# Kernel optimization log

Measured on AMD Instinct MI355X. Metric: run time of the kernel, lower is better.

## Reference

```python
"""YOCO-style hybrid decoder trunk: differential-attention self-decoder layers followed by
sliding-window GQA (with attention sinks) cross-decoder layers that all read ONE shared K/V.

Every layer is a Conformer-style macaron: x += 1/2 SwiGLU(RMSNorm(x)); x += mixer(RMSNorm(x));
x += 1/2 SwiGLU(RMSNorm(x)). Partial rotary (theta 500000, first quarter of every head dim).

Inputs:  x (BATCH, SEQ, D_MODEL) float32, positions (BATCH, SEQ) int32, plus parameters.
Output:  (BATCH, SEQ, D_MODEL) float32 (after the final RMSNorm).
"""
import math
import jax, jax.numpy as jnp
from jax import lax

D_MODEL = 1024
BATCH = 8
SEQ = 8192
DEPTH = 4

N_A_LAYERS = DEPTH // 2
N_B_LAYERS = DEPTH - N_A_LAYERS

DIFF_HEADS = 8
DIFF_SUB_DIM = D_MODEL // (2 * DIFF_HEADS)
DIFF_V_DIM = 2 * DIFF_SUB_DIM

SWA_Q_HEADS = 16
SWA_KV_HEADS = 2
SWA_HEAD_DIM = D_MODEL // SWA_Q_HEADS
SWA_GROUP = SWA_Q_HEADS // SWA_KV_HEADS
SWA_KV_WIDTH = SWA_KV_HEADS * SWA_HEAD_DIM
WINDOW = 128
BLOCK = 128

D_FF = 2816

ROPE_THETA = 500000.0
ROT_DIM = SWA_HEAD_DIM // 4

NORM_EPS = 1e-5


def rms_norm(x, g):
    xf = x.astype(jnp.float32)
    y = xf * lax.rsqrt(jnp.mean(xf * xf, axis=-1, keepdims=True) + NORM_EPS)
    return (y * g.astype(jnp.float32)).astype(x.dtype)


def rope_tables(positions):
    inv_freq = ROPE_THETA ** (-jnp.arange(0, ROT_DIM, 2, dtype=jnp.float32) / ROT_DIM)
    ang = positions.astype(jnp.float32)[..., None] * inv_freq
    return jnp.cos(ang), jnp.sin(ang)


def apply_partial_rope(x, cos, sin):
    half = cos.shape[-1]
    rot = 2 * half
    bshape = cos.shape[:2] + (1,) * (x.ndim - 3) + (half,)
    c = cos.reshape(bshape).astype(x.dtype)
    s = sin.reshape(bshape).astype(x.dtype)
    x1 = x[..., :half]
    x2 = x[..., half:rot]
    return jnp.concatenate([x1 * c - x2 * s, x2 * c + x1 * s, x[..., rot:]], axis=-1)


def swiglu(x, w_gate, w_up, w_down):
    return (jax.nn.silu(x @ w_gate) * (x @ w_up)) @ w_down


def diff_attention(u, w_qkv, w_o, lq1, lk1, lq2, lk2, g_sub, cos, sin, lambda_init):
    """Causal differential attention over all positions, swept in BLOCK-query blocks."""
    B, S, _ = u.shape
    nblk = S // BLOCK
    qkv = u @ w_qkv
    q, k, v = jnp.split(qkv, [D_MODEL, 2 * D_MODEL], axis=-1)
    q = apply_partial_rope(q.reshape(B, S, DIFF_HEADS, 2, DIFF_SUB_DIM), cos, sin)
    k = apply_partial_rope(k.reshape(B, S, DIFF_HEADS, 2, DIFF_SUB_DIM), cos, sin)
    v = v.reshape(B, S, DIFF_HEADS, DIFF_V_DIM)
    f32 = jnp.float32
    lam = (jnp.exp(jnp.sum(lq1.astype(f32) * lk1.astype(f32)))
           - jnp.exp(jnp.sum(lq2.astype(f32) * lk2.astype(f32))) + lambda_init)
    scale = DIFF_SUB_DIM ** -0.5
    q_blocks = q.reshape(B, nblk, BLOCK, DIFF_HEADS, 2, DIFF_SUB_DIM).transpose(1, 0, 2, 3, 4, 5)
    key_idx = jnp.arange(S)

    def one_block(args):
        q_blk, blk = args
        s = jnp.einsum('bqhcd,bkhcd->bhcqk', q_blk, k).astype(f32) * scale
        q_idx = blk * BLOCK + jnp.arange(BLOCK)
        causal = key_idx[None, :] <= q_idx[:, None]
        p = jax.nn.softmax(jnp.where(causal, s, -jnp.inf), axis=-1)
        a = p[:, :, 0] - lam * p[:, :, 1]
        return jnp.einsum('bhqk,bkhe->bqhe', a.astype(v.dtype), v)

    o = lax.map(one_block, (q_blocks, jnp.arange(nblk)))
    o = o.transpose(1, 0, 2, 3, 4).reshape(B, S, DIFF_HEADS, DIFF_V_DIM)
    o = rms_norm(o, g_sub) * (1.0 - lambda_init)
    return o.reshape(B, S, D_MODEL) @ w_o


def banded(t):
    B, S = t.shape[:2]
    tb = t.reshape(B, S // BLOCK, BLOCK, SWA_KV_HEADS, SWA_HEAD_DIM)
    prev = jnp.concatenate([jnp.zeros_like(tb[:, :1]), tb[:, :-1]], axis=1)
    return jnp.concatenate([prev, tb], axis=2)


def shared_kv(h, g_kv, w_k, b_k, w_v, b_v, cos, sin):
    """The one K/V (rotary applied to K) read by every mixer-B layer."""
    B, S, _ = h.shape
    u = rms_norm(h, g_kv)
    k = apply_partial_rope((u @ w_k + b_k).reshape(B, S, SWA_KV_HEADS, SWA_HEAD_DIM), cos, sin)
    v = (u @ w_v + b_v).reshape(B, S, SWA_KV_HEADS, SWA_HEAD_DIM)
    return banded(k), banded(v)


def band_mask(nblk):
    i = jnp.arange(BLOCK)[:, None]
    j = jnp.arange(2 * BLOCK)[None, :]
    dist = i + BLOCK - j
    in_win = (dist >= 0) & (dist < WINDOW)
    has_prev = (jnp.arange(nblk) > 0)[:, None, None]
    return in_win[None] & (has_prev | (j >= BLOCK)[None])


def swa_sink_attention(u, w_q, b_q, sinks, w_o, b_o, k_band, v_band, cos, sin):
    """Causal sliding-window GQA with a learned per-head sink logit in the softmax denominator."""
    B, S, _ = u.shape
    nblk = S // BLOCK
    q = apply_partial_rope((u @ w_q + b_q).reshape(B, S, SWA_Q_HEADS, SWA_HEAD_DIM), cos, sin)
    q = q.reshape(B, nblk, BLOCK, SWA_KV_HEADS, SWA_GROUP, SWA_HEAD_DIM)
    f32 = jnp.float32
    s = jnp.einsum('bnqhgd,bnkhd->bnhgqk', q, k_band).astype(f32) * (SWA_HEAD_DIM ** -0.5)
    mask = band_mask(nblk)[None, :, None, None]
    s = jnp.where(mask, s, -jnp.inf)
    sink = sinks.astype(f32).reshape(1, 1, SWA_KV_HEADS, SWA_GROUP, 1, 1)
    m = jnp.maximum(jnp.max(s, axis=-1, keepdims=True), sink)
    p = jnp.exp(s - m)
    p = p / (jnp.sum(p, axis=-1, keepdims=True) + jnp.exp(sink - m))
    o = jnp.einsum('bnhgqk,bnkhd->bnqhgd', p.astype(v_band.dtype), v_band)
    return o.reshape(B, S, D_MODEL) @ w_o + b_o


def setup_inputs(seed: int = 0) -> dict:
    key = jax.random.key(seed)
    ks = iter(jax.random.split(key, 40))
    f32 = jnp.float32

    def dense(shape, fan_in):
        return jax.random.normal(next(ks), shape, f32) * (fan_in ** -0.5)

    def gain(shape):
        return 1.0 + 0.02 * jax.random.normal(next(ks), shape, f32)

    def small(shape, s):
        return s * jax.random.normal(next(ks), shape, f32)

    x = jax.random.normal(next(ks), (BATCH, SEQ, D_MODEL), f32)
    offsets = jax.random.randint(next(ks), (BATCH, 1), 0, 4096, dtype=jnp.int32)
    positions = jnp.arange(SEQ, dtype=jnp.int32)[None, :] + offsets
    return {
        "x": x,
        "positions": positions,
        "ln_ffn1": gain((DEPTH, D_MODEL)),
        "ffn1_w_gate": dense((DEPTH, D_MODEL, D_FF), D_MODEL),
        "ffn1_w_up": dense((DEPTH, D_MODEL, D_FF), D_MODEL),
        "ffn1_w_down": dense((DEPTH, D_FF, D_MODEL), D_FF),
        "ln_mix": gain((DEPTH, D_MODEL)),
        "ln_ffn2": gain((DEPTH, D_MODEL)),
        "ffn2_w_gate": dense((DEPTH, D_MODEL, D_FF), D_MODEL),
        "ffn2_w_up": dense((DEPTH, D_MODEL, D_FF), D_MODEL),
        "ffn2_w_down": dense((DEPTH, D_FF, D_MODEL), D_FF),
        "a_w_qkv": dense((N_A_LAYERS, D_MODEL, 3 * D_MODEL), D_MODEL),
        "a_w_o": dense((N_A_LAYERS, D_MODEL, D_MODEL), D_MODEL),
        "a_lambda_q1": small((N_A_LAYERS, DIFF_SUB_DIM), 0.1),
        "a_lambda_k1": small((N_A_LAYERS, DIFF_SUB_DIM), 0.1),
        "a_lambda_q2": small((N_A_LAYERS, DIFF_SUB_DIM), 0.1),
        "a_lambda_k2": small((N_A_LAYERS, DIFF_SUB_DIM), 0.1),
        "a_subln": gain((N_A_LAYERS, DIFF_V_DIM)),
        "b_w_q": dense((N_B_LAYERS, D_MODEL, D_MODEL), D_MODEL),
        "b_b_q": small((N_B_LAYERS, D_MODEL), 0.02),
        "b_sinks": small((N_B_LAYERS, SWA_Q_HEADS), 0.5),
        "b_w_o": dense((N_B_LAYERS, D_MODEL, D_MODEL), D_MODEL),
        "b_b_o": small((N_B_LAYERS, D_MODEL), 0.02),
        "kv_norm": gain((D_MODEL,)),
        "kv_w_k": dense((D_MODEL, SWA_KV_WIDTH), D_MODEL),
        "kv_b_k": small((SWA_KV_WIDTH,), 0.02),
        "kv_w_v": dense((D_MODEL, SWA_KV_WIDTH), D_MODEL),
        "kv_b_v": small((SWA_KV_WIDTH,), 0.02),
        "final_norm": gain((D_MODEL,)),
    }


def reference(x, positions, ln_ffn1, ffn1_w_gate, ffn1_w_up, ffn1_w_down, ln_mix, ln_ffn2,
              ffn2_w_gate, ffn2_w_up, ffn2_w_down, a_w_qkv, a_w_o, a_lambda_q1, a_lambda_k1,
              a_lambda_q2, a_lambda_k2, a_subln, b_w_q, b_b_q, b_sinks, b_w_o, b_b_o,
              kv_norm, kv_w_k, kv_b_k, kv_w_v, kv_b_v, final_norm):
    cos, sin = rope_tables(positions)
    h = x
    k_band = None
    v_band = None
    for layer in range(DEPTH):
        h = h + 0.5 * swiglu(rms_norm(h, ln_ffn1[layer]), ffn1_w_gate[layer],
                             ffn1_w_up[layer], ffn1_w_down[layer])
        u = rms_norm(h, ln_mix[layer])
        if layer < N_A_LAYERS:
            a = layer
            lambda_init = 0.8 - 0.6 * math.exp(-0.3 * layer)
            h = h + diff_attention(u, a_w_qkv[a], a_w_o[a], a_lambda_q1[a], a_lambda_k1[a],
                                   a_lambda_q2[a], a_lambda_k2[a], a_subln[a], cos, sin,
                                   lambda_init)
        else:
            b = layer - N_A_LAYERS
            h = h + swa_sink_attention(u, b_w_q[b], b_b_q[b], b_sinks[b], b_w_o[b], b_b_o[b],
                                       k_band, v_band, cos, sin)
        h = h + 0.5 * swiglu(rms_norm(h, ln_ffn2[layer]), ffn2_w_gate[layer],
                             ffn2_w_up[layer], ffn2_w_down[layer])
        if layer == N_A_LAYERS - 1:
            k_band, v_band = shared_kv(h, kv_norm, kv_w_k, kv_b_k, kv_w_v, kv_b_v, cos, sin)
    return rms_norm(h, final_norm)
```

## Files before the change

kernel.hip:

```cpp
#include <hip/hip_runtime.h>
#include <cstdio>
#include <cstdint>
namespace pg8 {
#define PG8_LAS __attribute__((address_space(3)))
typedef unsigned short bf16_t;
typedef short bf16x8 __attribute__((ext_vector_type(8)));
typedef float f32x4 __attribute__((ext_vector_type(4)));
typedef unsigned u32x4 __attribute__((ext_vector_type(4)));
constexpr int BM = 256, BK = 64, HALF = 128, HTB = HALF * BK * 2  , STAGE_BYTES = 8 * HTB, NXCD = 8, WGM = 8;

__host__ __device__ __forceinline__ int lds_byte(int r, int c) { const int st = (r >> 4) * 2 + (c >> 5), rr = r & 15, cc = c & 31, ob = rr * 64 + cc * 2; return st * 1024 + (ob ^ (((ob >> 9) & 1) << 5)); }
__host__ __device__ __forceinline__ void stage_rc(int b, int& R, int& C) { const int st = b / 1024, sb = b % 1024, swz = sb ^ (((sb >> 9) & 1) << 5); R = (st >> 1) * 16 + swz / 64; C = (st & 1) * 32 + (swz % 64) / 2; }
__host__ __device__ __forceinline__ int perm32(int rho) { const int n = rho >> 4, i = rho & 15; return 8 * (i >> 2) + 4 * n + (i & 3); }

struct Unit { int pm, pn; };
struct Gemm { const bf16_t* A; const bf16_t* Bt; int M, N, K; int w0; };

struct StaticOrder {
    int nM, nN, nwg, G, c;
    __host__ __device__ void init(int M, int N, int G_, int c_) { nM = M / BM; nN = N / BM; nwg = nM * nN; G = G_; c = c_; }
    __host__ __device__ bool next(int i, Unit& u) const {
        const long L = (long)i * G + c; if (L >= nwg) return false;
        int wgid = (int)L; { const int q = nwg / NXCD, r = nwg % NXCD, xcd = wgid % NXCD, off = wgid / NXCD; wgid = (xcd < r ? xcd * (q + 1) : r * (q + 1) + (xcd - r) * q) + off; }
        const int nig = WGM * nN, gid = wgid / nig, fm = gid * WGM, gsz = (nM - fm) < WGM ? (nM - fm) : WGM;
        u.pm = fm + ((wgid % nig) % gsz); u.pn = (wgid % nig) / gsz; return true;
    }
    __device__ __forceinline__ void a_ready(const Unit&) const {}
    __device__ __forceinline__ void done(const Unit&) const {}
};

__device__ __forceinline__ unsigned cvt_pk_bf16(float lo, float hi) { unsigned r; asm volatile("v_cvt_pk_bf16_f32 %0, %1, %2" : "=v"(r) : "v"(lo), "v"(hi)); return r; }
typedef float f32x2 __attribute__((ext_vector_type(2)));
__device__ __forceinline__ float shflx(float v, int m, int lane) { return __builtin_bit_cast(float, __builtin_amdgcn_ds_bpermute((lane ^ m) << 2, __builtin_bit_cast(int, v))); }
__device__ __forceinline__ void row_rs8(const float* ssp, int row0, int fr, int fq, float (&rsv)[8]) {
    f32x4 q[8];
#pragma unroll
    for (int i = 0; i < 8; ++i) q[i] = *((const f32x4*)(ssp + (size_t)(row0 + (i >> 2) * HALF + (i & 3) * 16) * 16) + fq);
#pragma unroll
    for (int i = 0; i < 8; ++i) asm volatile("" : "+v"(q[i]));
#pragma unroll
    for (int i = 0; i < 8; ++i) { float s = (q[i][0] + q[i][1]) + (q[i][2] + q[i][3]); s += shflx(s, 16, fr + 16 * fq); s += shflx(s, 32, fr + 16 * fq); rsv[i] = __builtin_amdgcn_rsqf(s * (1.0f / 1024.0f) + 1e-5f); }
}
typedef float f32x2 __attribute__((ext_vector_type(2))); typedef __bf16 bf16x2v __attribute__((ext_vector_type(2)));
__device__ __forceinline__ unsigned cvtpk(f32x2 v) { return __builtin_bit_cast(unsigned, __builtin_convertvector(v, bf16x2v)); }
__device__ __forceinline__ f32x2 swiglu_pk(f32x2 g, f32x2 u, float c1, float c2) {
    const f32x2 a = g * c1; f32x2 e; e.x = __builtin_amdgcn_exp2f(a.x); e.y = __builtin_amdgcn_exp2f(a.y);
    const f32x2 d = e + 1.0f; f32x2 r; r.x = __builtin_amdgcn_rcpf(d.x); r.y = __builtin_amdgcn_rcpf(d.y);
    return ((g * u) * c2) * r;
}
struct EpiSwiGLU {
    static constexpr bool PERM = true, AFTER_DRAIN = false; static constexpr int NST = 8;
    bf16_t* O; int ldc; const float* ssp;
    __device__ __forceinline__ void prefetch(const Unit&, PG8_LAS unsigned char*, int, int) const {}
    __device__ __forceinline__ void operator()(const f32x4 (&acc)[2][2][4][2], const Unit& u, int wr, int wc, int fr, int fq) const {
        const int row0 = u.pm * BM + wr * 64 + fr, col0 = u.pn * HALF + wc * 32 + 8 * fq;
        float rsv[8]; row_rs8(ssp, row0, fr, fq, rsv);
#pragma unroll
        for (int ai = 0; ai < 2; ++ai)
#pragma unroll
            for (int m = 0; m < 4; ++m) {
                const int row = row0 + ai * HALF + m * 16; const float rs = rsv[ai * 4 + m], c1 = -1.4426950408889634f * rs, c2 = rs * rs;
                u32x4 w;
#pragma unroll
                for (int n = 0; n < 2; ++n) {
                    const f32x4 g = acc[ai][0][m][n], up = acc[ai][1][m][n];
                    const f32x2 lo = swiglu_pk((f32x2){g[0], g[1]}, (f32x2){up[0], up[1]}, c1, c2), hi = swiglu_pk((f32x2){g[2], g[3]}, (f32x2){up[2], up[3]}, c1, c2);
                    w[2 * n] = cvtpk(lo); w[2 * n + 1] = cvtpk(hi);
                }
                *(u32x4*)(O + (size_t)row * ldc + col0) = w;
            }
    }
};
__device__ __forceinline__ float bf_lo(unsigned w) { return __builtin_bit_cast(float, w << 16); }
__device__ __forceinline__ float bf_hi(unsigned w) { return __builtin_bit_cast(float, w & 0xffff0000u); }
// ... 3 lines not shown
    __device__ __forceinline__ void prefetch(const Unit& u, PG8_LAS unsigned char* lds, int tid, int wid) const {
#pragma unroll
        for (int j = 0; j < 2; ++j) { const int L = tid * 2 + j, row = L >> 2, seg = L & 3;
            __builtin_amdgcn_global_load_lds((const unsigned*)(hb + (size_t)(u.pm * BM + row) * 1024 + u.pn * BM + seg * 64), (PG8_LAS unsigned*)(lds + STAGE_BYTES + 1024 + wid * 512 + j * 256), 4, 0, 0); }
    }
    __device__ __forceinline__ void operator()(const f32x4 (&acc)[2][2][4][2], const Unit& u, int wr, int wc, int fr, int fq) const {
        const int row0 = u.pm * BM + wr * 64 + fr, col0 = u.pn * BM + wc * 32 + 8 * fq;
        f32x4 bv[2][2];
#pragma unroll
        for (int bj = 0; bj < 2; ++bj)
#pragma unroll
            for (int n = 0; n < 2; ++n) bv[bj][n] = bias ? *(const f32x4*)(bias + col0 + bj * HALF + 4 * n) : (f32x4){0.f, 0.f, 0.f, 0.f};
#pragma unroll
        for (int ai = 0; ai < 2; ++ai) {
            u32x4 hw[4][2];
#pragma unroll
            for (int m = 0; m < 4; ++m)
#pragma unroll
                for (int bj = 0; bj < 2; ++bj) hw[m][bj] = *(const u32x4*)(hb + (size_t)(row0 + ai * HALF + m * 16) * 1024 + col0 + bj * HALF);
#pragma unroll
            for (int m = 0; m < 4; ++m) asm volatile("" : "+v"(hw[m][0]), "+v"(hw[m][1]));
#pragma unroll
            for (int m = 0; m < 4; ++m) {
                const int row = row0 + ai * HALF + m * 16; const size_t off = (size_t)row * 1024 + col0; float ss = 0.f;
#pragma unroll
                for (int bj = 0; bj < 2; ++bj) {
                    const u32x4 hwv = hw[m][bj];
                    const f32x4 h0 = (f32x4){bf_lo(hwv.x), bf_hi(hwv.x), bf_lo(hwv.y), bf_hi(hwv.y)}, h1 = (f32x4){bf_lo(hwv.z), bf_hi(hwv.z), bf_lo(hwv.w), bf_hi(hwv.w)};
                    const f32x4 v0 = h0 + (acc[ai][bj][m][0] + bv[bj][0]) * alpha, v1 = h1 + (acc[ai][bj][m][1] + bv[bj][1]) * alpha;
                    ss += (v0[0] * v0[0] + v0[1] * v0[1]) + (v0[2] * v0[2] + v0[3] * v0[3]); ss += (v1[0] * v1[0] + v1[1] * v1[1]) + (v1[2] * v1[2] + v1[3] * v1[3]);
                    u32x4 w; w.x = cvt_pk_bf16(v0[0], v0[1]); w.y = cvt_pk_bf16(v0[2], v0[3]); w.z = cvt_pk_bf16(v1[0], v1[1]); w.w = cvt_pk_bf16(v1[2], v1[3]);
                    *(u32x4*)(hb + off + bj * HALF) = w;
                }
                ss += shflx(ss, 16, fr + 16 * fq); ss += shflx(ss, 32, fr + 16 * fq);
                if (fq == 0) ssp[(size_t)row * 16 + u.pn * 4 + wc] = ss;
            }
        }
    }
};
__device__ __forceinline__ float h2f_lo(unsigned w) { return (float)__builtin_bit_cast(_Float16, (unsigned short)(w & 0xffffu)); }
__device__ __forceinline__ float h2f_hi(unsigned w) { return (float)__builtin_bit_cast(_Float16, (unsigned short)(w >> 16)); }
struct EpiProj {
    static constexpr bool PERM = true, AFTER_DRAIN = false; static constexpr int NST = 16;
    bf16_t* O; int ldc; const float* ssp; const float* bias; const unsigned* rope; int split_cols; size_t split_stride; int rope_cols, q_cols; float qscale;
    __device__ __forceinline__ void prefetch(const Unit&, PG8_LAS unsigned char*, int, int) const {}
    __device__ __forceinline__ void operator()(const f32x4 (&acc)[2][2][4][2], const Unit& u, int wr, int wc, int fr, int fq) const {
        const int row0 = u.pm * BM + wr * 64 + fr; int colt = u.pn * BM; bf16_t* base = O;
        if (split_cols) { const int t = colt / split_cols; base += (size_t)t * split_stride; colt -= t * split_cols; }
        const int col0 = colt + wc * 32 + 8 * fq, gcol0 = u.pn * BM + wc * 32 + 8 * fq, lane = fr + 16 * fq;
        f32x4 bv[2][2]; bool do_rope[2]; float sc[2];
#pragma unroll
        for (int bj = 0; bj < 2; ++bj) {
#pragma unroll
            for (int n = 0; n < 2; ++n) bv[bj][n] = bias ? *(const f32x4*)(bias + gcol0 + bj * HALF + 4 * n) : (f32x4){0.f, 0.f, 0.f, 0.f};
            const int wcol = u.pn * BM + bj * HALF + wc * 32;
            do_rope[bj] = (wcol < rope_cols) && ((wc & 1) == 0);
            sc[bj] = (wcol < q_cols) ? qscale : 1.0f;
        }
        const bool any_rope = do_rope[0] || do_rope[1];
        float rsv[8]; row_rs8(ssp, row0, fr, fq, rsv);
#pragma unroll
        for (int ai = 0; ai < 2; ++ai) {
            u32x4 rq[4];
            if (any_rope) {
#pragma unroll
                for (int m = 0; m < 4; ++m) rq[m] = *((const u32x4*)(rope + (size_t)(row0 + ai * HALF + m * 16) * 8) + (fq & 1));
#pragma unroll
                for (int m = 0; m < 4; ++m) asm volatile("" : "+v"(rq[m]));
            }
#pragma unroll
            for (int m = 0; m < 4; ++m) {
                const int row = row0 + ai * HALF + m * 16; const float rs = rsv[ai * 4 + m];
                bf16_t* rowp = base + (size_t)row * ldc + col0;
                f32x4 c0, c1, s0, s1;
                if (any_rope) {
                    const u32x4 mine = rq[m]; u32x4 oth;
#pragma unroll
                    for (int j = 0; j < 4; ++j) oth[j] = (unsigned)__builtin_amdgcn_ds_bpermute((lane ^ 16) << 2, (int)mine[j]);
                    const u32x4 cw = (fq & 1) ? oth : mine, sw = (fq & 1) ? mine : oth;
                    c0 = (f32x4){h2f_lo(cw[0]), h2f_hi(cw[0]), h2f_lo(cw[1]), h2f_hi(cw[1])}; c1 = (f32x4){h2f_lo(cw[2]), h2f_hi(cw[2]), h2f_lo(cw[3]), h2f_hi(cw[3])};
                    s0 = (f32x4){h2f_lo(sw[0]), h2f_hi(sw[0]), h2f_lo(sw[1]), h2f_hi(sw[1])}; s1 = (f32x4){h2f_lo(sw[2]), h2f_hi(sw[2]), h2f_lo(sw[3]), h2f_hi(sw[3])};
                }
#pragma unroll
                for (int bj = 0; bj < 2; ++bj) {
                    f32x4 v0 = acc[ai][bj][m][0] * rs + bv[bj][0], v1 = acc[ai][bj][m][1] * rs + bv[bj][1];
                    if (do_rope[bj]) {
                        f32x4 p0, p1;
#pragma unroll
                        for (int j = 0; j < 4; ++j) { p0[j] = shflx(v0[j], 16, lane); p1[j] = shflx(v1[j], 16, lane); }
                        if (fq == 0) { v0 = v0 * c0 - p0 * s0; v1 = v1 * c1 - p1 * s1; }
                        else if (fq == 1) { v0 = v0 * c0 + p0 * s0; v1 = v1 * c1 + p1 * s1; }
                    }
                    v0 = v0 * sc[bj]; v1 = v1 * sc[bj];
                    u32x4 w; w.x = cvt_pk_bf16(v0[0], v0[1]); w.y = cvt_pk_bf16(v0[2], v0[3]); w.z = cvt_pk_bf16(v1[0], v1[1]); w.w = cvt_pk_bf16(v1[2], v1[3]);
                    *(u32x4*)(rowp + bj * HALF) = w;
                }
            }
        }
    }
};

template <class Epi, class Sched, bool ALIGN_EPI = false, bool SP2 = false>
__device__ __forceinline__ void gemm_phase(PG8_LAS unsigned char* lds, const Gemm g, const Sched& S, const Epi& E) {
    int tid_ = g.w0 * 64 + (int)__builtin_amdgcn_mbcnt_hi(~0u, __builtin_amdgcn_mbcnt_lo(~0u, 0u)); asm volatile("" : "+v"(tid_));
    const int tid = tid_, wid = __builtin_amdgcn_readfirstlane(tid >> 6), lane = tid & 63, wr = wid >> 2, wc = wid & 3, fr = lane & 15, fq = lane >> 4;
    const int K = g.K, nt = K / BK;
    unsigned voffA[2], voffB[2];
#pragma unroll
    for (int i = 0; i < 2; ++i) { int R, C; stage_rc(tid * 16 + i * 8192, R, C); const int Rb = Epi::PERM ? ((R & ~31) + perm32(R & 31)) : R;
        voffA[i] = (unsigned)(R * K + C) * 2u; voffB[i] = (unsigned)(Rb * K + C) * 2u; }
    const size_t kstep = (size_t)(BK * 2);
    const size_t hstep = (size_t)HALF * K * 2;
    const size_t tstep = 2 * hstep;
    const unsigned ldsw = (unsigned)wid * 1024u;
    const int aoff = lds_byte(wr * 64 + fr, fq * 8), boff = lds_byte(wc * 32 + fr, fq * 8);
#define PG8_SA(b, h) (((b) * 2 + (h)) * HTB)
#define PG8_SB(b, h) ((4 + (b) * 2 + (h)) * HTB)
#define PG8_STAGE(bufoff, gbase, voff) do { _Pragma("unroll") for (int _i = 0; _i < 2; ++_i) \
        __builtin_amdgcn_global_load_lds((const unsigned*)((const char*)(gbase) + (voff)[_i]), (PG8_LAS unsigned*)(lds + (bufoff) + ldsw + _i * 8192), 16, 0, 0); } while (0)
#define PG8_LDA(dst, b, h) do { _Pragma("unroll") for (int m = 0; m < 4; ++m) _Pragma("unroll") for (int k = 0; k < 2; ++k) dst[m][k] = *(const PG8_LAS bf16x8*)(lds + PG8_SA(b, h) + aoff + m * 2048 + k * 1024); } while (0)
#define PG8_LDB(dst, b, h) do { _Pragma("unroll") for (int n = 0; n < 2; ++n) _Pragma("unroll") for (int k = 0; k < 2; ++k) dst[n][k] = *(const PG8_LAS bf16x8*)(lds + PG8_SB(b, h) + boff + n * 2048 + k * 1024); } while (0)
#define PG8_MMA(ai, bj, At, Bt) do { __builtin_amdgcn_s_setprio(1); _Pragma("unroll") for (int m = 0; m < 4; ++m) _Pragma("unroll") for (int n = 0; n < 2; ++n) _Pragma("unroll") for (int k = 0; k < 2; ++k) \
        acc[ai][bj][m][n] = __builtin_amdgcn_mfma_f32_16x16x32_bf16(Bt[n][k], At[m][k], acc[ai][bj][m][n], 0, 0, 0); __builtin_amdgcn_s_setprio(0); } while (0)
#define PG8_WAIT_V(n) asm volatile("s_waitcnt vmcnt(" #n ")" ::: "memory")
// ... 527 lines not shown
constexpr size_t WS_SSP = 5 * MiB;
constexpr size_t WS_KVBIAS = 9 * MiB;
constexpr size_t WS_W = 10 * MiB;
constexpr size_t W1T_B = 11 * MiB, W2T_B = 11 * MiB / 2;
constexpr size_t WS_W1T = WS_W, WS_W2T = WS_W + 88 * MiB, WS_WQKV = WS_W + 132 * MiB, WS_WO = WS_W + 144 * MiB, WS_WQ = WS_W + 152 * MiB, WS_WKV = WS_W + 156 * MiB;
constexpr size_t WS_HB = 168 * MiB;
constexpr size_t WS_KVS = 296 * MiB;
constexpr size_t WS_R = 328 * MiB;
constexpr size_t WS_ACT = WS_R, WS_Q = WS_R, WS_K = WS_R + 128 * MiB, WS_V = WS_R + 256 * MiB, WS_O12 = WS_R + 384 * MiB;
constexpr size_t WS_END = WS_O12 + 256 * MiB;
typedef unsigned short bf16;
#define LAS __attribute__((address_space(3)))
typedef unsigned v4u __attribute__((ext_vector_type(4)));
typedef unsigned v2u __attribute__((ext_vector_type(2)));
typedef float f32x4 __attribute__((ext_vector_type(4)));
typedef float f32x16 __attribute__((ext_vector_type(16)));
typedef short bf16x8 __attribute__((ext_vector_type(8)));
typedef float f32x2_t __attribute__((ext_vector_type(2))); typedef __bf16 bf16x2_t __attribute__((ext_vector_type(2)));
#define LDS_WAIT() asm volatile("s_waitcnt lgkmcnt(0)" ::: "memory")
__device__ __forceinline__ unsigned pk2(float lo, float hi) { f32x2_t v = {lo, hi}; bf16x2_t b = __builtin_convertvector(v, bf16x2_t); return __builtin_bit_cast(unsigned, b); }
__device__ __forceinline__ float bflo(unsigned w) { return __builtin_bit_cast(float, w << 16); }
__device__ __forceinline__ float bfhi(unsigned w) { return __builtin_bit_cast(float, w & 0xffff0000u); }
__device__ __forceinline__ float shflx(float v, int m, int lane) { return __builtin_bit_cast(float, __builtin_amdgcn_ds_bpermute((lane ^ m) << 2, __builtin_bit_cast(int, v))); }
__device__ __forceinline__ float wave_sum(float v, int lane) {
#pragma unroll
    for (int o = 1; o < 64; o <<= 1) v += shflx(v, o, lane);
    return v;
}
constexpr int RING_BYTES = 131072, LDS_BYTES = 147456;

struct Args { const float* in[29]; float* out; unsigned char* ws; int ph_lo, ph_hi; };
typedef const Args* ArgsP;

struct PItem { const float* W; const float* scale; bf16* WT; int K, N, mode, row_off, item; };
__device__ __forceinline__ void prep_load(const PItem& p, int lane, float (&v)[32]) {
    const int nblk = p.N / 32, kb = p.item / nblk, nb = p.item % nblk, k0 = 64 * kb, n0 = 32 * nb;
#pragma unroll
    for (int i = 0; i < 32; ++i) { const int kk = 2 * i + (lane >> 5); const float sc = p.scale ? p.scale[k0 + kk] : 1.0f; v[i] = p.W[(size_t)(k0 + kk) * p.N + n0 + (lane & 31)] * sc; }
}
__device__ __forceinline__ void prep_store(const PItem& p, int lane, LAS float* scr, const float (&v)[32]) {
    const int nblk = p.N / 32, kb = p.item / nblk, nb = p.item % nblk, k0 = 64 * kb, n0 = 32 * nb;
#pragma unroll
    for (int i = 0; i < 32; ++i) { const int kk = 2 * i + (lane >> 5); scr[kk * 33 + (lane & 31)] = v[i]; }
    LDS_WAIT(); asm volatile("" ::: "memory");
    const int drow0 = (p.mode == 0) ? (p.row_off + n0) : ((n0 >> 7) * 256 + (n0 & 127) + (p.mode == 2 ? 128 : 0));
    const int c = lane & 7;
#pragma unroll
    for (int j = 0; j < 4; ++j) { const int n = (lane >> 3) + 8 * j; const LAS float* s = scr + (8 * c) * 33 + n;
        v4u o; o.x = pk2(s[0 * 33], s[1 * 33]); o.y = pk2(s[2 * 33], s[3 * 33]); o.z = pk2(s[4 * 33], s[5 * 33]); o.w = pk2(s[6 * 33], s[7 * 33]);
        *(v4u*)(p.WT + (size_t)(drow0 + n) * p.K + k0 + 8 * c) = o; }
    LDS_WAIT(); asm volatile("" ::: "memory");
}
constexpr int PI_FFN = 1408, PN_FFN = 8 * 3 * PI_FFN, PN_A = 2 * 2048, PN_B = 2 * 1024, PN_KV = 128, PNITEMS = PN_FFN + PN_A + PN_B + PN_KV;
__device__ __forceinline__ void prep_decode(ArgsP a, unsigned char* ws, int it, PItem& p) {
    p.scale = nullptr; p.mode = 0; p.row_off = 0; p.K = 1024; p.N = 1024;
    if (it < PN_FFN) {
        const int lf = it / (3 * PI_FFN), rem = it % (3 * PI_FFN), which = rem / PI_FFN, l = lf >> 1, f = lf & 1; p.item = rem % PI_FFN;
        if (which < 2) { p.W = a->in[f ? (which ? 9 : 8) : (which ? 4 : 3)] + (size_t)l * 1024 * DFF; p.N = DFF; p.WT = (bf16*)(ws + WS_W1T + lf * W1T_B); p.scale = a->in[f ? 7 : 2] + l * 1024; p.mode = 1 + which; }
        else { p.W = a->in[f ? 10 : 5] + (size_t)l * DFF * 1024; p.K = DFF; p.WT = (bf16*)(ws + WS_W2T + lf * W2T_B); }
        return;
    }
    it -= PN_FFN;
    if (it < PN_A) {
        const int al = it / 2048, rem = it % 2048;
        if (rem < 1536) { p.W = a->in[11] + (size_t)al * 1024 * 3072; p.N = 3072; p.WT = (bf16*)(ws + WS_WQKV + al * 6 * MiB); p.scale = a->in[6] + al * 1024; p.item = rem; }
        else { p.W = a->in[12] + (size_t)al * 1024 * 1024; p.WT = (bf16*)(ws + WS_WO + al * 2 * MiB); p.item = rem - 1536; }
        return;
    }
    it -= PN_A;
    if (it < PN_B) {
        const int bl = it / 1024, rem = it % 1024;
        if (rem < 512) { p.W = a->in[18] + (size_t)bl * 1024 * 1024; p.WT = (bf16*)(ws + WS_WQ + bl * 2 * MiB); p.scale = a->in[6] + (2 + bl) * 1024; p.item = rem; }
        else { p.W = a->in[21] + (size_t)bl * 1024 * 1024; p.WT = (bf16*)(ws + WS_WO + (2 + bl) * 2 * MiB); p.item = rem - 512; }
        return;
    }
    it -= PN_B;
    { const int which = it / 64; p.W = a->in[which ? 26 : 24]; p.N = 128; p.WT = (bf16*)(ws + WS_WKV); p.scale = a->in[23]; p.row_off = which * 128; p.item = it % 64; }
}
__device__ __forceinline__ void prep_phase(ArgsP a, LAS unsigned char* lds, int gw, int NGW, int wave, int lane) {
    unsigned char* ws = a->ws;
    LAS float* scr = (LAS float*)(lds + wave * 16384);
    {
        PItem cur, nxt; float va[32], vb[32];
        int it = gw; bool have = it < PNITEMS;
        if (have) { prep_decode(a, ws, it, cur); prep_load(cur, lane, va); }
        while (have) {
            const int itn = it + NGW; const bool hn = itn < PNITEMS;
            if (hn) { prep_decode(a, ws, itn, nxt); prep_load(nxt, lane, vb); }
            prep_store(cur, lane, scr, va);
            if (hn) { cur = nxt;
#pragma unroll
                for (int i = 0; i < 32; ++i) va[i] = vb[i]; }
            it = itn; have = hn;
        }
    }
    const float* x = a->in[0]; bf16* hb = (bf16*)(ws + WS_HB); float* ssp = (float*)(ws + WS_SSP);
    for (int m0 = gw; m0 < M; m0 += 4 * NGW) {
        f32x4 V[4][4];
#pragma unroll
        for (int q = 0; q < 4; ++q) { const f32x4* xr = (const f32x4*)(x + (size_t)(m0 + q * NGW) * DM) + lane;
#pragma unroll
            for (int j = 0; j < 4; ++j) V[q][j] = xr[64 * j]; }
#pragma unroll
        for (int q = 0; q < 4; ++q) asm volatile("" : "+v"(V[q][0]), "+v"(V[q][1]), "+v"(V[q][2]), "+v"(V[q][3]));
#pragma unroll
        for (int q = 0; q < 4; ++q) { const int m = m0 + q * NGW; float s = 0.f;
#pragma unroll
        for (int j = 0; j < 4; ++j) { const f32x4 v = V[q][j]; s += (v[0] * v[0] + v[1] * v[1]) + (v[2] * v[2] + v[3] * v[3]); }
        s = wave_sum(s, lane);
        v2u* o8 = (v2u*)(hb + (size_t)m * DM) + lane;
#pragma unroll
        for (int j = 0; j < 4; ++j) { const f32x4 v = V[q][j]; v2u w; w.x = pk2(v[0], v[1]); w.y = pk2(v[2], v[3]); o8[64 * j] = w; }
        if (lane < 16) ssp[(size_t)m * 16 + lane] = (lane == 0) ? s : 0.f; }
    }
    const int* pos = (const int*)a->in[1]; unsigned* rope = (unsigned*)(ws + WS_ROPE);
    for (int e = gw * 64 + lane; e < M * 4; e += NGW * 64) {
        const int row = e >> 2, j = e & 3; float cs[2], sn[2];
#pragma unroll
        for (int k = 0; k < 2; ++k) { const int i = 2 * j + k;
            const float invf = (i == 0) ? 1.0f : (i == 1) ? 0.19392274474868576f : (i == 2) ? 0.03760603093086393f : (i == 3) ? 0.007292664737217109f : (i == 4) ? 0.001414213562373095f
                             : (i == 5) ? 0.0002742481756762073f : (i == 6) ? 5.318295896944988e-05f : 1.031338537721246e-05f;
            const float ang = (float)pos[row] * invf;
            const double ad = (double)ang; const double kq = __builtin_rint(ad * 0.15915494309189535); const float red = (float)(ad - kq * 6.283185307179586);
            cs[k] = cosf(red); sn[k] = sinf(red); }
        rope[(size_t)row * 8 + j] = __builtin_bit_cast(unsigned, __builtin_amdgcn_cvt_pkrtz(cs[0], cs[1]));
        rope[(size_t)row * 8 + 4 + j] = __builtin_bit_cast(unsigned, __builtin_amdgcn_cvt_pkrtz(sn[0], sn[1]));
    }
    if (gw == 0) { float* kb = (float*)(ws + WS_KVBIAS); kb[lane] = a->in[25][lane]; kb[64 + lane] = a->in[25][64 + lane]; kb[128 + lane] = a->in[27][lane]; kb[192 + lane] = a->in[27][64 + lane]; }
}

__device__ __forceinline__ void combine_phase(ArgsP a, int al, int gw, int NGW, int lane) {
    const float lambda_init = (al == 0) ? 0.2f : 0.35550906759096934f;
    const float d1 = wave_sum(a->in[13][al * 64 + lane] * a->in[14][al * 64 + lane], lane), d2 = wave_sum(a->in[15][al * 64 + lane] * a->in[16][al * 64 + lane], lane);
    const float lam = expf(d1) - expf(d2) + lambda_init;
    const float* gs = a->in[17] + al * 128 + (lane & 7) * 16; float g[16];
#pragma unroll
    for (int k = 0; k < 16; ++k) g[k] = gs[k] * (1.0f - lambda_init);
    const bf16* O12 = (const bf16*)(a->ws + WS_O12); bf16* OB = (bf16*)(a->ws + WS_Q);
    for (int row0 = gw; row0 < M; row0 += 4 * NGW) {
        v4u A0[4], A1[4], B0[4], B1[4];
#pragma unroll
        for (int q = 0; q < 4; ++q) { const int row = row0 + q * NGW; const v4u* p1 = (const v4u*)(O12 + (size_t)row * 2048 + lane * 16); const v4u* p2 = (const v4u*)(O12 + (size_t)row * 2048 + 1024 + lane * 16);
            A0[q] = p1[0]; A1[q] = p1[1]; B0[q] = p2[0]; B1[q] = p2[1]; }
#pragma unroll
        for (int q = 0; q < 4; ++q) asm volatile("" : "+v"(A0[q]), "+v"(A1[q]), "+v"(B0[q]), "+v"(B1[q]));
#pragma unroll
        for (int q = 0; q < 4; ++q) { const int row = row0 + q * NGW; const v4u a0 = A0[q], a1 = A1[q], b0 = B0[q], b1 = B1[q]; float o[16]; float ss = 0.f;
#pragma unroll
        for (int k = 0; k < 4; ++k) { o[2 * k] = bflo(a0[k]) - lam * bflo(b0[k]); o[2 * k + 1] = bfhi(a0[k]) - lam * bfhi(b0[k]); o[8 + 2 * k] = bflo(a1[k]) - lam * bflo(b1[k]); o[8 + 2 * k + 1] = bfhi(a1[k]) - lam * bfhi(b1[k]); }
#pragma unroll
        for (int k = 0; k < 16; ++k) ss += o[k] * o[k];
        ss += shflx(ss, 1, lane); ss += shflx(ss, 2, lane); ss += shflx(ss, 4, lane);
        const float r = __builtin_amdgcn_rsqf(ss * (1.0f / 128.0f) + EPS);
        v4u w0, w1;
#pragma unroll
        for (int k = 0; k < 4; ++k) { w0[k] = pk2(o[2 * k] * r * g[2 * k], o[2 * k + 1] * r * g[2 * k + 1]); w1[k] = pk2(o[8 + 2 * k] * r * g[8 + 2 * k], o[8 + 2 * k + 1] * r * g[8 + 2 * k + 1]); }
        v4u* po = (v4u*)(OB + (size_t)row * 1024 + lane * 16); po[0] = w0; po[1] = w1; }
    }
}

__device__ __forceinline__ void final_phase(ArgsP a, int gw, int NGW, int lane) {
// ... 197 lines not shown
            kind = (j == 0 || j == 5) ? K_UP : (j == 1 || j == 6) ? K_DOWN : (j == 2) ? K_QB : (j == 3) ? K_SWA : K_OUTB; }
        const int lf = l * 2 + f;
#ifdef PROBE_KIND
        if (rep == 0 && !((PROBE_KIND >> kind) & 1)) continue;
#endif
        int tid_ = w0 * 64 + (int)__builtin_amdgcn_mbcnt_hi(~0u, __builtin_amdgcn_mbcnt_lo(~0u, 0u)); asm volatile("" : "+v"(tid_));
        const int lane = tid_ & 63, wave = w0, gw = vcu * NWAVES + wave;

        if (false) {}
        else if (kind == K_UP) {
            pg8::Gemm g{HB, (const bf16*)(ws + WS_W1T + lf * W1T_B), M, 2 * DFF, DM, w0}; pg8::StaticOrder S; S.init(M, 2 * DFF, G, bx);
            pg8::EpiSwiGLU E{(bf16*)(ws + WS_ACT), DFF, SSP};
#ifndef SKIP_UP
            pg8::gemm_phase<pg8::EpiSwiGLU, pg8::StaticOrder, PG8_ALIGN, PG8_SP2>(L, g, S, E);
#endif
        }
        else if (kind == K_DOWN || kind == K_OUTA || kind == K_OUTB) {
            pg8::Gemm g; pg8::EpiResid E; E.hb = HB; E.ssp = SSP; E.bias = nullptr; E.alpha = 1.0f;
            g.M = M; g.N = DM; g.w0 = w0;
            if (kind == K_DOWN) { g.A = (const bf16*)(ws + WS_ACT); g.Bt = (const bf16*)(ws + WS_W2T + lf * W2T_B); g.K = DFF; E.alpha = 0.5f; }
            else if (kind == K_OUTA) { g.A = (const bf16*)(ws + WS_Q); g.Bt = (const bf16*)(ws + WS_WO + l * 2 * MiB); g.K = DM; }
            else { g.A = (const bf16*)(ws + WS_K); g.Bt = (const bf16*)(ws + WS_WO + l * 2 * MiB); g.K = DM; E.bias = ap->in[22] + (l - 2) * 1024; }
#ifdef PROBE_KIND
            if (rep == 0) { E.alpha = 0.0f; }
#endif
            pg8::StaticOrder S; S.init(M, DM, G, bx);
#ifndef SKIP_RESID
            pg8::gemm_phase<pg8::EpiResid, pg8::StaticOrder, PG8_ALIGN, PG8_SP2>(L, g, S, E);
#endif
        }
        else if (kind == K_QKV || kind == K_QB || kind == K_KV) {
            pg8::Gemm g; pg8::EpiProj E; g.A = HB; g.M = M; g.K = DM; g.w0 = w0; E.ssp = SSP; E.rope = ROPE; E.qscale = C2;
            if (kind == K_QKV) { g.Bt = (const bf16*)(ws + WS_WQKV + l * 6 * MiB); g.N = 3 * DM; E.O = (bf16*)(ws + WS_Q); E.ldc = DM; E.bias = nullptr; E.split_cols = DM; E.split_stride = (size_t)M * DM; E.rope_cols = 2 * DM; E.q_cols = DM; }
            else if (kind == K_QB) { g.Bt = (const bf16*)(ws + WS_WQ + (l - 2) * 2 * MiB); g.N = DM; E.O = (bf16*)(ws + WS_Q); E.ldc = DM; E.bias = ap->in[19] + (l - 2) * 1024; E.split_cols = 0; E.split_stride = 0; E.rope_cols = DM; E.q_cols = DM; }
            else { g.Bt = (const bf16*)(ws + WS_WKV); g.N = 256; E.O = (bf16*)(ws + WS_KVS); E.ldc = 256; E.bias = (const float*)(ws + WS_KVBIAS); E.split_cols = 0; E.split_stride = 0; E.rope_cols = 128; E.q_cols = 0; }
            pg8::StaticOrder S; S.init(M, g.N, G, bx);
#ifndef SKIP_PROJ
            pg8::gemm_phase<pg8::EpiProj, pg8::StaticOrder, PG8_ALIGN, PG8_SP2>(L, g, S, E);
#endif
        }
        else if (kind == K_ATTN) {
            const attn_body::AttnTensors AT{(const attn_body::bf16*)(ws + WS_Q), (const attn_body::bf16*)(ws + WS_K), (const attn_body::bf16*)(ws + WS_V), (attn_body::bf16*)(ws + WS_O12)};
#ifndef SKIP_ATTN
            attn_body::attn_phase<8>((char*)lds, AT, vcu, G, w0);
#endif
        }
        else if (kind == K_COMB) {
#ifndef SKIP_COMB
 combine_phase(ap, l, gw, NGW, lane);
#endif
 }
        else if (kind == K_SWA) {
#ifndef SKIP_SWA
 swa_phase(L, (const bf16*)(ws + WS_Q), (const bf16*)(ws + WS_KVS), (bf16*)(ws + WS_K), ap->in[20] + (l - 2) * 16, bx, G, w0);
#endif
 }
        else {
#ifndef SKIP_FINAL
 final_phase(ap, gw, NGW, lane);
#endif
 }
#ifdef PROBE_KIND
        if (vp + 1 < 2 * ph_hi) grid.sync();
#else
        if (ph + 1 < ph_hi) { XcdBarrier xb_; xb_.bar = (unsigned*)ws; xb_.x = xb_xcc_id(); xb_.st = XST; xcd_barrier(xb_, tid_ == 0); }
#ifdef PROBE_SYNC
        for (int i_ = 0; i_ < PROBE_SYNC; ++i_) grid.sync();
#endif
#endif
    }
}

extern "C" void kernel_launch(void* const* d_in, const int* in_sizes, int n_in, void* d_out, int out_size, void* d_ws, size_t ws_size, hipStream_t stream) {
    static int grid = 0;
    if (grid == 0) {
        if (n_in != 29 || in_sizes[0] != M * DM || out_size != M * DM || ws_size < WS_END) { fprintf(stderr, "kernel_launch: unexpected shapes: n_in %d in0 %d out %d ws %zu (need %zu)\n", n_in, n_in > 0 ? in_sizes[0] : -1, out_size, ws_size, (size_t)WS_END); grid = -1; return; }
        int dev = 0, cus = 0, per_cu = 0;
        if (hipGetDevice(&dev) != hipSuccess || hipDeviceGetAttribute(&cus, hipDeviceAttributeMultiprocessorCount, dev) != hipSuccess) { grid = -1; return; }
        if (hipFuncSetAttribute((const void*)yoco_fwd, hipFuncAttributeMaxDynamicSharedMemorySize, LDS_BYTES) != hipSuccess) { fprintf(stderr, "kernel_launch: hipFuncSetAttribute failed\n"); grid = -1; return; }
        if (hipOccupancyMaxActiveBlocksPerMultiprocessor(&per_cu, (const void*)yoco_fwd, NWAVES * 64, LDS_BYTES) != hipSuccess || per_cu < 1) { fprintf(stderr, "kernel_launch: occupancy query says %d\n", per_cu); per_cu = 1; }
        (void)hipGetLastError();
        grid = 256; while (grid > cus) grid >>= 1;
    }
    if (grid < 0) return;
    Args a{};
    for (int i = 0; i < 29; ++i) a.in[i] = (const float*)d_in[i];
    a.out = (float*)d_out; a.ws = (unsigned char*)d_ws;
#if MK_N_LAUNCHES == 1
    a.ph_lo = 0; a.ph_hi = NPHASES;
    void* kargs[] = {&a};
    hipError_t e = hipLaunchCooperativeKernel((const void*)yoco_fwd, dim3(grid), dim3(NWAVES * 64), kargs, LDS_BYTES, stream);
    if (e != hipSuccess) fprintf(stderr, "kernel_launch: cooperative launch failed: %s (grid %d)\n", hipGetErrorString(e), grid);
#else
    for (int ph = 0; ph < NPHASES; ++ph) {
        a.ph_lo = ph; a.ph_hi = ph + 1;
        hipLaunchKernelGGL(yoco_fwd, dim3(grid), dim3(NWAVES * 64), LDS_BYTES, stream, a);
// ... 4 lines not shown
```

Measured before the change: 13.99 ms.

## Interleave rotary weight columns so RoPE pairs stay in-lane; use permlane swaps for row sums

During prep, the rotary columns of the Q/K/QKV weight transposes, and their biases, are permuted so each rotated pair lands in adjacent columns within one lane. The cos/sin table is repacked as interleaved (cos,sin) pairs. This lets the projection epilogue apply RoPE with no cross-lane bpermute exchanges of values or tables. Row-sum reductions in the norm paths now use permlane16/32 swaps instead of ds_bpermute, which cuts LDS-crossbar traffic in the epilogues, but the output head-dim order must stay consistent with what the attention consumers expect.

```diff
diff --git a/kernel.hip b/kernel.hip
--- a/kernel.hip
+++ b/kernel.hip
@@ -32,6 +32,10 @@
 __device__ __forceinline__ unsigned cvt_pk_bf16(float lo, float hi) { unsigned r; asm volatile("v_cvt_pk_bf16_f32 %0, %1, %2" : "=v"(r) : "v"(lo), "v"(hi)); return r; }
 typedef float f32x2 __attribute__((ext_vector_type(2)));
 __device__ __forceinline__ float shflx(float v, int m, int lane) { return __builtin_bit_cast(float, __builtin_amdgcn_ds_bpermute((lane ^ m) << 2, __builtin_bit_cast(int, v))); }
+__device__ __forceinline__ unsigned xor16u(unsigned v, int fq) { auto rr = __builtin_amdgcn_permlane16_swap(v, v, false, false); const unsigned a = rr[0], b = rr[1]; return (fq & 1) ? a : b; }
+__device__ __forceinline__ float xor16f(float v, int fq) { return __uint_as_float(xor16u(__float_as_uint(v), fq)); }
+__device__ __forceinline__ float pairsum16(float v) { auto rr = __builtin_amdgcn_permlane16_swap(__float_as_uint(v), __float_as_uint(v), false, false); const float a = __uint_as_float(rr[0]), b = __uint_as_float(rr[1]); return a + b; }
+__device__ __forceinline__ float pairsum32(float v) { auto rr = __builtin_amdgcn_permlane32_swap(__float_as_uint(v), __float_as_uint(v), false, false); const float a = __uint_as_float(rr[0]), b = __uint_as_float(rr[1]); return a + b; }
 __device__ __forceinline__ void row_rs8(const float* ssp, int row0, int fr, int fq, float (&rsv)[8]) {
     f32x4 q[8];
 #pragma unroll
@@ -39,7 +43,7 @@
 #pragma unroll
     for (int i = 0; i < 8; ++i) asm volatile("" : "+v"(q[i]));
 #pragma unroll
-    for (int i = 0; i < 8; ++i) { float s = (q[i][0] + q[i][1]) + (q[i][2] + q[i][3]); s += shflx(s, 16, fr + 16 * fq); s += shflx(s, 32, fr + 16 * fq); rsv[i] = __builtin_amdgcn_rsqf(s * (1.0f / 1024.0f) + 1e-5f); }
+    for (int i = 0; i < 8; ++i) { float s = (q[i][0] + q[i][1]) + (q[i][2] + q[i][3]); s = pairsum16(s); s = pairsum32(s); rsv[i] = __builtin_amdgcn_rsqf(s * (1.0f / 1024.0f) + 1e-5f); }
 }
 typedef float f32x2 __attribute__((ext_vector_type(2))); typedef __bf16 bf16x2v __attribute__((ext_vector_type(2)));
 __device__ __forceinline__ unsigned cvtpk(f32x2 v) { return __builtin_bit_cast(unsigned, __builtin_convertvector(v, bf16x2v)); }
@@ -109,7 +113,7 @@
                     u32x4 w; w.x = cvt_pk_bf16(v0[0], v0[1]); w.y = cvt_pk_bf16(v0[2], v0[3]); w.z = cvt_pk_bf16(v1[0], v1[1]); w.w = cvt_pk_bf16(v1[2], v1[3]);
                     *(u32x4*)(hb + off + bj * HALF) = w;
                 }
-                ss += shflx(ss, 16, fr + 16 * fq); ss += shflx(ss, 32, fr + 16 * fq);
+                ss = pairsum16(ss); ss = pairsum32(ss);
                 if (fq == 0) ssp[(size_t)row * 16 + u.pn * 4 + wc] = ss;
             }
         }
@@ -149,24 +153,19 @@
             for (int m = 0; m < 4; ++m) {
                 const int row = row0 + ai * HALF + m * 16; const float rs = rsv[ai * 4 + m];
                 bf16_t* rowp = base + (size_t)row * ldc + col0;
-                f32x4 c0, c1, s0, s1;
+                float cs_[4], sn_[4];
                 if (any_rope) {
-                    const u32x4 mine = rq[m]; u32x4 oth;
-#pragma unroll
-                    for (int j = 0; j < 4; ++j) oth[j] = (unsigned)__builtin_amdgcn_ds_bpermute((lane ^ 16) << 2, (int)mine[j]);
-                    const u32x4 cw = (fq & 1) ? oth : mine, sw = (fq & 1) ? mine : oth;
-                    c0 = (f32x4){h2f_lo(cw[0]), h2f_hi(cw[0]), h2f_lo(cw[1]), h2f_hi(cw[1])}; c1 = (f32x4){h2f_lo(cw[2]), h2f_hi(cw[2]), h2f_lo(cw[3]), h2f_hi(cw[3])};
-                    s0 = (f32x4){h2f_lo(sw[0]), h2f_hi(sw[0]), h2f_lo(sw[1]), h2f_hi(sw[1])}; s1 = (f32x4){h2f_lo(sw[2]), h2f_hi(sw[2]), h2f_lo(sw[3]), h2f_hi(sw[3])};
+                    const u32x4 w4 = rq[m];
+#pragma unroll
+                    for (int k = 0; k < 4; ++k) { cs_[k] = h2f_lo(w4[k]); sn_[k] = h2f_hi(w4[k]); }
                 }
 #pragma unroll
                 for (int bj = 0; bj < 2; ++bj) {
                     f32x4 v0 = acc[ai][bj][m][0] * rs + bv[bj][0], v1 = acc[ai][bj][m][1] * rs + bv[bj][1];
-                    if (do_rope[bj]) {
-                        f32x4 p0, p1;
-#pragma unroll
-                        for (int j = 0; j < 4; ++j) { p0[j] = shflx(v0[j], 16, lane); p1[j] = shflx(v1[j], 16, lane); }
-                        if (fq == 0) { v0 = v0 * c0 - p0 * s0; v1 = v1 * c1 - p1 * s1; }
-                        else if (fq == 1) { v0 = v0 * c0 + p0 * s0; v1 = v1 * c1 + p1 * s1; }
+                    if (do_rope[bj] && fq < 2) {
+                        const f32x4 a0 = v0, a1 = v1;
+                        v0[0] = a0[0] * cs_[0] - a0[1] * sn_[0]; v0[1] = a0[1] * cs_[0] + a0[0] * sn_[0]; v0[2] = a0[2] * cs_[1] - a0[3] * sn_[1]; v0[3] = a0[3] * cs_[1] + a0[2] * sn_[1];
+                        v1[0] = a1[0] * cs_[2] - a1[1] * sn_[2]; v1[1] = a1[1] * cs_[2] + a1[0] * sn_[2]; v1[2] = a1[2] * cs_[3] - a1[3] * sn_[3]; v1[3] = a1[3] * cs_[3] + a1[2] * sn_[3];
                     }
                     v0 = v0 * sc[bj]; v1 = v1 * sc[bj];
                     u32x4 w; w.x = cvt_pk_bf16(v0[0], v0[1]); w.y = cvt_pk_bf16(v0[2], v0[3]); w.z = cvt_pk_bf16(v1[0], v1[1]); w.w = cvt_pk_bf16(v1[2], v1[3]);
@@ -760,7 +759,7 @@
 struct Args { const float* in[29]; float* out; unsigned char* ws; int ph_lo, ph_hi; };
 typedef const Args* ArgsP;
 
-struct PItem { const float* W; const float* scale; bf16* WT; int K, N, mode, row_off, item; };
+struct PItem { const float* W; const float* scale; bf16* WT; int K, N, mode, row_off, item, perm_cols; };
 __device__ __forceinline__ void prep_load(const PItem& p, int lane, float (&v)[32]) {
     const int nblk = p.N / 32, kb = p.item / nblk, nb = p.item % nblk, k0 = 64 * kb, n0 = 32 * nb;
 #pragma unroll
@@ -773,15 +772,17 @@
     LDS_WAIT(); asm volatile("" ::: "memory");
     const int drow0 = (p.mode == 0) ? (p.row_off + n0) : ((n0 >> 7) * 256 + (n0 & 127) + (p.mode == 2 ? 128 : 0));
     const int c = lane & 7;
+    const bool permi = (n0 < p.perm_cols) && ((n0 & 63) == 0);
 #pragma unroll
     for (int j = 0; j < 4; ++j) { const int n = (lane >> 3) + 8 * j; const LAS float* s = scr + (8 * c) * 33 + n;
         v4u o; o.x = pk2(s[0 * 33], s[1 * 33]); o.y = pk2(s[2 * 33], s[3 * 33]); o.z = pk2(s[4 * 33], s[5 * 33]); o.w = pk2(s[6 * 33], s[7 * 33]);
-        *(v4u*)(p.WT + (size_t)(drow0 + n) * p.K + k0 + 8 * c) = o; }
+        const int nn = (permi && n < 16) ? ((n < 8) ? 2 * n : 2 * (n - 8) + 1) : n;
+        *(v4u*)(p.WT + (size_t)(drow0 + nn) * p.K + k0 + 8 * c) = o; }
     LDS_WAIT(); asm volatile("" ::: "memory");
 }
 constexpr int PI_FFN = 1408, PN_FFN = 8 * 3 * PI_FFN, PN_A = 2 * 2048, PN_B = 2 * 1024, PN_KV = 128, PNITEMS = PN_FFN + PN_A + PN_B + PN_KV;
 __device__ __forceinline__ void prep_decode(ArgsP a, unsigned char* ws, int it, PItem& p) {
-    p.scale = nullptr; p.mode = 0; p.row_off = 0; p.K = 1024; p.N = 1024;
+    p.scale = nullptr; p.mode = 0; p.row_off = 0; p.K = 1024; p.N = 1024; p.perm_cols = 0;
     if (it < PN_FFN) {
         const int lf = it / (3 * PI_FFN), rem = it % (3 * PI_FFN), which = rem / PI_FFN, l = lf >> 1, f = lf & 1; p.item = rem % PI_FFN;
         if (which < 2) { p.W = a->in[f ? (which ? 9 : 8) : (which ? 4 : 3)] + (size_t)l * 1024 * DFF; p.N = DFF; p.WT = (bf16*)(ws + WS_W1T + lf * W1T_B); p.scale = a->in[f ? 7 : 2] + l * 1024; p.mode = 1 + which; }
@@ -791,19 +792,19 @@
     it -= PN_FFN;
     if (it < PN_A) {
         const int al = it / 2048, rem = it % 2048;
-        if (rem < 1536) { p.W = a->in[11] + (size_t)al * 1024 * 3072; p.N = 3072; p.WT = (bf16*)(ws + WS_WQKV + al * 6 * MiB); p.scale = a->in[6] + al * 1024; p.item = rem; }
+        if (rem < 1536) { p.W = a->in[11] + (size_t)al * 1024 * 3072; p.N = 3072; p.WT = (bf16*)(ws + WS_WQKV + al * 6 * MiB); p.scale = a->in[6] + al * 1024; p.item = rem; p.perm_cols = 2048; }
         else { p.W = a->in[12] + (size_t)al * 1024 * 1024; p.WT = (bf16*)(ws + WS_WO + al * 2 * MiB); p.item = rem - 1536; }
         return;
     }
     it -= PN_A;
     if (it < PN_B) {
         const int bl = it / 1024, rem = it % 1024;
-        if (rem < 512) { p.W = a->in[18] + (size_t)bl * 1024 * 1024; p.WT = (bf16*)(ws + WS_WQ + bl * 2 * MiB); p.scale = a->in[6] + (2 + bl) * 1024; p.item = rem; }
+        if (rem < 512) { p.W = a->in[18] + (size_t)bl * 1024 * 1024; p.WT = (bf16*)(ws + WS_WQ + bl * 2 * MiB); p.scale = a->in[6] + (2 + bl) * 1024; p.item = rem; p.perm_cols = 1024; }
         else { p.W = a->in[21] + (size_t)bl * 1024 * 1024; p.WT = (bf16*)(ws + WS_WO + (2 + bl) * 2 * MiB); p.item = rem - 512; }
         return;
     }
     it -= PN_B;
-    { const int which = it / 64; p.W = a->in[which ? 26 : 24]; p.N = 128; p.WT = (bf16*)(ws + WS_WKV); p.scale = a->in[23]; p.row_off = which * 128; p.item = it % 64; }
+    { const int which = it / 64; p.W = a->in[which ? 26 : 24]; p.N = 128; p.WT = (bf16*)(ws + WS_WKV); p.scale = a->in[23]; p.row_off = which * 128; p.item = it % 64; p.perm_cols = which ? 0 : 128; }
 }
 __device__ __forceinline__ void prep_phase(ArgsP a, LAS unsigned char* lds, int gw, int NGW, int wave, int lane) {
     unsigned char* ws = a->ws;
@@ -851,10 +852,16 @@
             const float ang = (float)pos[row] * invf;
             const double ad = (double)ang; const double kq = __builtin_rint(ad * 0.15915494309189535); const float red = (float)(ad - kq * 6.283185307179586);
             cs[k] = cosf(red); sn[k] = sinf(red); }
-        rope[(size_t)row * 8 + j] = __builtin_bit_cast(unsigned, __builtin_amdgcn_cvt_pkrtz(cs[0], cs[1]));
-        rope[(size_t)row * 8 + 4 + j] = __builtin_bit_cast(unsigned, __builtin_amdgcn_cvt_pkrtz(sn[0], sn[1]));
-    }
-    if (gw == 0) { float* kb = (float*)(ws + WS_KVBIAS); kb[lane] = a->in[25][lane]; kb[64 + lane] = a->in[25][64 + lane]; kb[128 + lane] = a->in[27][lane]; kb[192 + lane] = a->in[27][64 + lane]; }
+        rope[(size_t)row * 8 + 2 * j] = __builtin_bit_cast(unsigned, __builtin_amdgcn_cvt_pkrtz(cs[0], sn[0]));
+        rope[(size_t)row * 8 + 2 * j + 1] = __builtin_bit_cast(unsigned, __builtin_amdgcn_cvt_pkrtz(cs[1], sn[1]));
+    }
+    if (gw < 17) {
+        float* kb = (float*)(ws + WS_KVBIAS);
+        for (int i = lane; i < 128; i += 64) {
+            if (gw == 0) { const int hcol = i & 63; const int dst = (i & ~63) + ((hcol < 16) ? ((hcol < 8) ? 2 * hcol : 2 * (hcol - 8) + 1) : hcol); kb[dst] = a->in[25][i]; kb[128 + i] = a->in[27][i]; }
+            else { const int n = (gw - 1) * 128 + i, hcol = n & 63; const int dst = (n & ~63) + ((hcol < 16) ? ((hcol < 8) ? 2 * hcol : 2 * (hcol - 8) + 1) : hcol); kb[256 + dst] = a->in[19][n]; }
+        }
+    }
 }
 
 __device__ __forceinline__ void combine_phase(ArgsP a, int al, int gw, int NGW, int lane) {
@@ -1118,9 +1125,12 @@
         else if (kind == K_QKV || kind == K_QB || kind == K_KV) {
             pg8::Gemm g; pg8::EpiProj E; g.A = HB; g.M = M; g.K = DM; g.w0 = w0; E.ssp = SSP; E.rope = ROPE; E.qscale = C2;
             if (kind == K_QKV) { g.Bt = (const bf16*)(ws + WS_WQKV + l * 6 * MiB); g.N = 3 * DM; E.O = (bf16*)(ws + WS_Q); E.ldc = DM; E.bias = nullptr; E.split_cols = DM; E.split_stride = (size_t)M * DM; E.rope_cols = 2 * DM; E.q_cols = DM; }
-            else if (kind == K_QB) { g.Bt = (const bf16*)(ws + WS_WQ + (l - 2) * 2 * MiB); g.N = DM; E.O = (bf16*)(ws + WS_Q); E.ldc = DM; E.bias = ap->in[19] + (l - 2) * 1024; E.split_cols = 0; E.split_stride = 0; E.rope_cols = DM; E.q_cols = DM; }
+            else if (kind == K_QB) { g.Bt = (const bf16*)(ws + WS_WQ + (l - 2) * 2 * MiB); g.N = DM; E.O = (bf16*)(ws + WS_Q); E.ldc = DM; E.bias = (const float*)(ws + WS_KVBIAS) + 256 + (l - 2) * 1024; E.split_cols = 0; E.split_stride = 0; E.rope_cols = DM; E.q_cols = DM; }
             else { g.Bt = (const bf16*)(ws + WS_WKV); g.N = 256; E.O = (bf16*)(ws + WS_KVS); E.ldc = 256; E.bias = (const float*)(ws + WS_KVBIAS); E.split_cols = 0; E.split_stride = 0; E.rope_cols = 128; E.q_cols = 0; }
             pg8::StaticOrder S; S.init(M, g.N, G, bx);
+#ifdef PROBE_TWICE_QB
+            if (kind == K_QB) { pg8::gemm_phase<pg8::EpiProj, pg8::StaticOrder, PG8_ALIGN, PG8_SP2>(L, g, S, E); asm volatile("s_waitcnt vmcnt(0)" ::: "memory"); __syncthreads(); }
+#endif
 #ifndef SKIP_PROJ
             pg8::gemm_phase<pg8::EpiProj, pg8::StaticOrder, PG8_ALIGN, PG8_SP2>(L, g, S, E);
 #endif
@@ -1147,7 +1157,7 @@
 #endif
  }
 #ifdef PROBE_KIND
-        if (vp + 1 < 2 * ph_hi) grid.sync();
+        if (vp + 1 < 2 * ph_hi) { XcdBarrier xb_; xb_.bar = (unsigned*)ws; xb_.x = xb_xcc_id(); xb_.st = XST; xcd_barrier(xb_, tid_ == 0); }
 #else
         if (ph + 1 < ph_hi) { XcdBarrier xb_; xb_.bar = (unsigned*)ws; xb_.x = xb_xcc_id(); xb_.st = XST; xcd_barrier(xb_, tid_ == 0); }
 #ifdef PROBE_SYNC
```

Result: no change. 13.89 ms (-0.8%).
